# Kernel tuning notes

Measured on AMD Instinct MI355X. Metric: run time of the kernel, lower is better.

## Reference

```python
import math
import jax, jax.numpy as jnp
from jax import lax
import numpy as np

D_MODEL = 1024
BATCH = 4
SEQ = 4096
DEPTH = 1
DEC_BATCH = 32
DEC_SEQ = 4
PAST_LEN = 8192
PAGE_SIZE = 128

HEAD_DIM = 64
NSA_HEADS = 8
NSA_KV_HEADS = 2
NSA_GROUP = NSA_HEADS // NSA_KV_HEADS
CMP_LEN = 32
CMP_STRIDE = 16
CMP_RATIO = CMP_LEN // CMP_STRIDE
CMP_HIDDEN = 64
SLC_BLOCK = 64
SLC_RATIO = SLC_BLOCK // CMP_STRIDE
N_SELECT = 16
WINDOW = 512
Q_BLOCK = 128
N_KV_SLOTS = 6
GLA_HEADS = 4
GLA_DK = 64
GLA_DV = 128
GLA_LOWRANK = 16
GLA_NORMALIZER = 16.0
GLA_CHUNK = 32
N_BUCKETS = 32
MAX_DISTANCE = 128
D_FF = ((8 * D_MODEL + 767) // 768) * 256
D_PLE = 256
EPS = 1e-6
NEG_INF = -1e30
FORCED_SCORE = 1e9

NSA_Q_DIM = NSA_HEADS * HEAD_DIM
NSA_KV_DIM = N_KV_SLOTS * NSA_KV_HEADS * HEAD_DIM
NSA_GATE_DIM = 3 * NSA_HEADS
GLA_QK_DIM = GLA_HEADS * GLA_DK
GLA_V_DIM = GLA_HEADS * GLA_DV
MIX_WIDTH = NSA_Q_DIM + GLA_V_DIM
IN_SPLITS = (NSA_Q_DIM, NSA_KV_DIM, NSA_GATE_DIM, GLA_QK_DIM, GLA_QK_DIM, GLA_V_DIM, GLA_LOWRANK, GLA_V_DIM)
IN_DIM = sum(IN_SPLITS)


def rmsnorm(x, g):
    xf = x.astype(jnp.float32)
    xf = xf * lax.rsqrt(jnp.mean(xf * xf, axis=-1, keepdims=True) + EPS)
    return xf.astype(x.dtype) * g


def t5_bucket(dist):
    n = jnp.maximum(dist, 0)
    max_exact = N_BUCKETS // 2
    nf = jnp.maximum(n, 1).astype(jnp.float32)
    large = max_exact + (jnp.log(nf / max_exact) / math.log(MAX_DISTANCE / max_exact)
                         * (N_BUCKETS - max_exact)).astype(jnp.int32)
    large = jnp.minimum(large, N_BUCKETS - 1)
    return jnp.where(n < max_exact, n, large)


def split_projection(xn, w_in):
    B, T, _ = xn.shape
    offs = np.cumsum(IN_SPLITS)[:-1].tolist()
    q_n, kv, gt, q_g, k_g, v_g, lr, g_g = jnp.split(xn @ w_in, offs, axis=-1)
    q_n = q_n.reshape(B, T, NSA_KV_HEADS, NSA_GROUP, HEAD_DIM)
    kv = kv.reshape(B, T, N_KV_SLOTS, NSA_KV_HEADS, HEAD_DIM)
    gt = jax.nn.sigmoid(gt).reshape(B, T, 3, NSA_KV_HEADS, NSA_GROUP, 1)
    q_g = q_g.reshape(B, T, GLA_HEADS, GLA_DK) * (GLA_DK ** -0.5)
    k_g = k_g.reshape(B, T, GLA_HEADS, GLA_DK)
    v_g = v_g.reshape(B, T, GLA_HEADS, GLA_DV)
    g_g = g_g.reshape(B, T, GLA_HEADS, GLA_DV)
    return q_n, kv, gt, q_g, k_g, v_g, lr, g_g


def compress_rows(rows, pe, w1, w2):
    B, T, G, HD = rows.shape
    nb = T // CMP_STRIDE
    sub = rows[:, :nb * CMP_STRIDE].reshape(B, nb, CMP_STRIDE, G, HD)
    pe_r = pe.reshape(CMP_RATIO, CMP_STRIDE, HD)
    w1_r = w1.reshape(CMP_RATIO, CMP_STRIDE, HD, CMP_HIDDEN)
    n_cmp = nb - CMP_RATIO + 1
    h = sum(jnp.einsum('bnsgd,sdh->bngh', sub[:, j:j + n_cmp] + pe_r[j][:, None, :], w1_r[j])
            for j in range(CMP_RATIO))
    return jnp.einsum('bngh,hd->bngd', jax.nn.gelu(h), w2)


def nsa_query_block(q, pos, k_cmp, v_cmp, k_slc, v_slc, rel_bias):
    B, Q, G, R, _ = q.shape
    scale = HEAD_DIM ** -0.5
    n_cmp = k_cmp.shape[1]
    n_slc = k_slc.shape[2]
    blk_end = jnp.arange(n_cmp, dtype=jnp.int32) * CMP_STRIDE + (CMP_LEN - 1)
    dist_c = pos[:, None] - blk_end[None, :]
    vis_c = (dist_c >= 0)[None, :, :, None, None]
    bias_c = rel_bias[t5_bucket(dist_c)].reshape(Q, n_cmp, G, R)
    s_c = jnp.einsum('bqgrd,bngd->bqngr', q, k_cmp).astype(jnp.float32) * scale + bias_c
    p_c = jax.nn.softmax(jnp.where(vis_c, s_c, NEG_INF), axis=2) * vis_c
    o_cmp = jnp.einsum('bqngr,bngd->bqgrd', p_c.astype(v_cmp.dtype), v_cmp)
    imp = jnp.swapaxes(p_c.sum(-1), 2, 3)
    lead = CMP_RATIO - 1
    total = SLC_RATIO * n_slc + lead
    imp = jnp.pad(imp, ((0, 0), (0, 0), (0, 0), (lead, total - lead - n_cmp)))
    span = SLC_RATIO * (n_slc - 1) + 1
    imp_slc = sum(imp[..., m - n + lead: m - n + lead + span: SLC_RATIO]
                  for m in range(SLC_RATIO) for n in range(CMP_RATIO))
    blk = jnp.arange(n_slc, dtype=jnp.int32)[None, :]
    cur = (pos // SLC_BLOCK)[:, None]
    vis_s = blk * SLC_BLOCK <= pos[:, None]
    forced = (blk == 0) | (blk == cur) | (blk == cur - 1)
    score = jnp.where(forced[None, :, None], FORCED_SCORE,
                      jnp.where(vis_s[None, :, None], imp_slc, -1.0))
    n_sel = min(N_SELECT, n_slc)
    _, idx = lax.top_k(score, n_sel)
    b_idx = jnp.arange(B)[:, None, None, None]
    g_idx = jnp.arange(G)[None, None, :, None]
    n_keys = n_sel * SLC_BLOCK
    ks = k_slc[b_idx, g_idx, idx].reshape(B, Q, G, n_keys, HEAD_DIM)
    vs = v_slc[b_idx, g_idx, idx].reshape(B, Q, G, n_keys, HEAD_DIM)
    key_pos = (idx[..., None] * SLC_BLOCK + jnp.arange(SLC_BLOCK, dtype=jnp.int32)).reshape(B, Q, G, n_keys)
    dist_s = pos[None, :, None, None] - key_pos
    table_g = rel_bias.reshape(N_BUCKETS, G, R).transpose(1, 0, 2)
    bias_s = table_g[g_idx, t5_bucket(dist_s)]
    s_s = jnp.einsum('bqgrd,bqgkd->bqgkr', q, ks).astype(jnp.float32) * scale + bias_s
    p_s = jax.nn.softmax(jnp.where((dist_s >= 0)[..., None], s_s, NEG_INF), axis=3)
    o_slc = jnp.einsum('bqgkr,bqgkd->bqgrd', p_s.astype(vs.dtype), vs)
    return o_cmp, o_slc


def nsa_global(q, pos, rows, cmp_pe, cmp_w1, cmp_w2, rel_bias, q_block):
    B, T = rows.shape[:2]
    k_cmp = compress_rows(rows[:, :, 0], cmp_pe[0], cmp_w1[0], cmp_w2[0])
    v_cmp = compress_rows(rows[:, :, 1], cmp_pe[1], cmp_w1[1], cmp_w2[1])
    n_slc = -(-T // SLC_BLOCK)
    slc = jnp.pad(rows[:, :, 2:4], ((0, 0), (0, n_slc * SLC_BLOCK - T), (0, 0), (0, 0), (0, 0)))
    slc = slc.reshape(B, n_slc, SLC_BLOCK, 2, NSA_KV_HEADS, HEAD_DIM).transpose(3, 0, 4, 1, 2, 5)
    Q = q.shape[1]
    nqb = Q // q_block
    qb = jnp.swapaxes(q.reshape(B, nqb, q_block, NSA_KV_HEADS, NSA_GROUP, HEAD_DIM), 0, 1)
    pb = pos.reshape(nqb, q_block)
    o_cmp, o_slc = lax.map(
        lambda a: nsa_query_block(a[0], a[1], k_cmp, v_cmp, slc[0], slc[1], rel_bias), (qb, pb))
    o_cmp = jnp.swapaxes(o_cmp, 0, 1).reshape(B, Q, NSA_KV_HEADS, NSA_GROUP, HEAD_DIM)
    o_slc = jnp.swapaxes(o_slc, 0, 1).reshape(B, Q, NSA_KV_HEADS, NSA_GROUP, HEAD_DIM)
    return o_cmp, o_slc


def window_attend(q, k, v, q_pos, k_pos, rel_bias):
    B, N, Q, G, R, _ = q.shape
    K = k.shape[2]
    dist = q_pos[:, :, None] - k_pos[:, None, :]
    valid = ((dist >= 0) & (dist < WINDOW) & (k_pos[:, None, :] >= 0))[None, :, :, :, None, None]
    bias = rel_bias[t5_bucket(dist)].reshape(N, Q, K, G, R)
    s = jnp.einsum('bnqgrd,bnkgd->bnqkgr', q, k).astype(jnp.float32) * (HEAD_DIM ** -0.5) + bias
    p = jax.nn.softmax(jnp.where(valid, s, NEG_INF), axis=3)
    return jnp.einsum('bnqkgr,bnkgd->bnqgrd', p.astype(v.dtype), v)


def gla_chunked(q, k, v, log_a, s0):
    B, T, H, _ = q.shape
    DV = v.shape[-1]
    C = min(GLA_CHUNK, T)
    nc = -(-T // C)
    pad = nc * C - T

    def blocks(a):
        a = jnp.pad(a.astype(jnp.float32), ((0, 0), (0, pad), (0, 0), (0, 0)))
        return jnp.swapaxes(a.reshape(B, nc, C, H, a.shape[-1]), 0, 1)

    causal = jnp.tril(jnp.ones((C, C), dtype=bool))

    def step(S, blk):
        qc, kc, vc, ac = blk
        b = jnp.cumsum(ac, axis=1)
        qe = qc * jnp.exp(b)
        ke = kc * jnp.exp(-b)
        att = jnp.where(causal, jnp.einsum('bihd,bjhd->bhij', qe, ke), 0.0)
        o = jnp.einsum('bhij,bjhv->bihv', att, vc) + jnp.einsum('bihd,bhdv->bihv', qe, S)
        b_last = b[:, -1]
        kd = kc * jnp.exp(b_last[:, None] - b)
        S = S * jnp.exp(b_last)[..., None] + jnp.einsum('bjhd,bjhv->bhdv', kd, vc)
        return S, o

    S, o = lax.scan(step, s0.astype(jnp.float32), (blocks(q), blocks(k), blocks(v), blocks(log_a)))
    o = jnp.swapaxes(o, 0, 1).reshape(B, nc * C, H, DV)[:, :T]
    return o, S


def gla_branch(q_g, k_g, v_g, lr, w_gk, b_gk, s0):
    B, T = q_g.shape[:2]
    log_a = jax.nn.log_sigmoid((lr @ w_gk + b_gk).astype(jnp.float32)) / GLA_NORMALIZER
    o, S = gla_chunked(q_g, k_g, v_g, log_a.reshape(B, T, GLA_HEADS, GLA_DK), s0)
    return o.astype(q_g.dtype), S


def mixer_output(o_cmp, o_slc, o_win, gates, o_gla, g_gla, gla_norm, w_o):
    B, T = o_cmp.shape[:2]
    o_nsa = (gates[:, :, 0] * o_cmp + gates[:, :, 1] * o_slc + gates[:, :, 2] * o_win).reshape(B, T, NSA_Q_DIM)
    o_g = (rmsnorm(o_gla, gla_norm) * jax.nn.silu(g_gla)).reshape(B, T, GLA_V_DIM)
    return jnp.concatenate([o_nsa, o_g], axis=-1) @ w_o


def mix_prompt(xn, w_in, cmp_pe, cmp_w1, cmp_w2, w_gk, b_gk, gla_norm, w_o, rel_bias):
    B, T, _ = xn.shape
    q_n, kv, gates, q_g, k_g, v_g, lr, g_g = split_projection(xn, w_in)
    pos = jnp.arange(T, dtype=jnp.int32)
    o_cmp, o_slc = nsa_global(q_n, pos, kv[:, :, :4], cmp_pe, cmp_w1, cmp_w2, rel_bias, min(Q_BLOCK, T))
    nb = T // Q_BLOCK
    nwb = WINDOW // Q_BLOCK
    wk = jnp.pad(kv[:, :, 4:], ((0, 0), (nwb * Q_BLOCK, 0), (0, 0), (0, 0), (0, 0)))
    wk = wk.reshape(B, nb + nwb, Q_BLOCK, 2, NSA_KV_HEADS, HEAD_DIM)
    band = jnp.concatenate([wk[:, j:j + nb] for j in range(nwb + 1)], axis=2)
    k_pos = (jnp.arange(nb, dtype=jnp.int32)[:, None] - nwb) * Q_BLOCK + jnp.arange((nwb + 1) * Q_BLOCK, dtype=jnp.int32)[None, :]
    o_win = window_attend(q_n.reshape(B, nb, Q_BLOCK, NSA_KV_HEADS, NSA_GROUP, HEAD_DIM),
                          band[:, :, :, 0], band[:, :, :, 1], pos.reshape(nb, Q_BLOCK), k_pos, rel_bias)
    o_win = o_win.reshape(B, T, NSA_KV_HEADS, NSA_GROUP, HEAD_DIM)
    s0 = jnp.zeros((B, GLA_HEADS, GLA_DK, GLA_DV), jnp.float32)
    o_gla, s_new = gla_branch(q_g, k_g, v_g, lr, w_gk, b_gk, s0)
    out = mixer_output(o_cmp, o_slc, o_win, gates, o_gla, g_g, gla_norm, w_o)
# ... rest of the reference not shown
```

## Files before the change

kernel.hip:

```cpp
#include <hip/hip_runtime.h>
#include <cstdio>
#include <cstdint>

constexpr int DM = 1024, TP = 16384, TS = 128, MTOT = TP + TS, MPAD = 16640, SEQ = 4096, NBATCH = 4, DBATCH = 32, DSEQ = 4, PAST = 8192;
constexpr int NPROJ = 3072, DFF = 2816, DPLE = 256, NGU = 2 * DFF;
constexpr int C_QN = 0, C_KV = 512, C_WIN = 1024, C_GT = 1280, C_QG = 1304, C_KG = 1560, C_VG = 1816, C_LR = 2328, C_GG = 2344, NIN = 2856;
constexpr float EPS = 1e-6f;
constexpr size_t O_Y = 0, O_KV = (size_t)MTOT * 1024, O_WINP = O_KV + (size_t)MTOT * 512, O_WINS = O_WINP + 4 * 512 * 256,
                 O_GLAP = O_WINS + (size_t)32 * 512 * 256, O_GLAS = O_GLAP + 4 * 4 * 64 * 128, O_END = O_GLAS + (size_t)32 * 4 * 64 * 128;
namespace pg8 {
#define PG8_LAS __attribute__((address_space(3)))
typedef unsigned short bf16_t;
typedef short bf16x8 __attribute__((ext_vector_type(8)));
typedef float f32x4 __attribute__((ext_vector_type(4)));
typedef unsigned u32x4 __attribute__((ext_vector_type(4)));
constexpr int BM = 256, BK = 64, HALF = 128, HTB = HALF * BK * 2  , STAGE_BYTES = 8 * HTB, NXCD = 8, WGM = 8;

__host__ __device__ __forceinline__ int lds_byte(int r, int c) { const int st = (r >> 4) * 2 + (c >> 5), rr = r & 15, cc = c & 31, ob = rr * 64 + cc * 2; return st * 1024 + (ob ^ (((ob >> 9) & 1) << 5)); }
__host__ __device__ __forceinline__ void stage_rc(int b, int& R, int& C) { const int st = b / 1024, sb = b % 1024, swz = sb ^ (((sb >> 9) & 1) << 5); R = (st >> 1) * 16 + swz / 64; C = (st & 1) * 32 + (swz % 64) / 2; }
__host__ __device__ __forceinline__ int perm32(int rho) { const int n = rho >> 4, i = rho & 15; return 8 * (i >> 2) + 4 * n + (i & 3); }

struct Unit { int pm, pn; };
struct Gemm { const bf16_t* A; const bf16_t* Bt; int M, N, K; };

struct StaticOrder {
    int nM, nN, nwg, G, c;
    __host__ __device__ void init(int M, int N, int G_, int c_) { nM = M / BM; nN = N / BM; nwg = nM * nN; G = G_; c = c_; }
    __host__ __device__ bool next(int i, Unit& u) const {
        const long L = (long)i * G + c; if (L >= nwg) return false;
        int wgid = (int)L; { const int q = nwg / NXCD, r = nwg % NXCD, xcd = wgid % NXCD, off = wgid / NXCD; wgid = (xcd < r ? xcd * (q + 1) : r * (q + 1) + (xcd - r) * q) + off; }
        const int nig = WGM * nN, gid = wgid / nig, fm = gid * WGM, gsz = (nM - fm) < WGM ? (nM - fm) : WGM;
        u.pm = fm + ((wgid % nig) % gsz); u.pn = (wgid % nig) / gsz; return true;
    }
    __device__ __forceinline__ void a_ready(const Unit&) const {}
    __device__ __forceinline__ void done(const Unit&) const {}
};

__device__ __forceinline__ unsigned cvt_pk_bf16(float lo, float hi) { unsigned r; asm volatile("v_cvt_pk_bf16_f32 %0, %1, %2" : "=v"(r) : "v"(lo), "v"(hi)); return r; }

__device__ __forceinline__ u32x4 pack8(const f32x4 v0, const f32x4 v1) { u32x4 w; w.x = cvt_pk_bf16(v0[0], v0[1]); w.y = cvt_pk_bf16(v0[2], v0[3]); w.z = cvt_pk_bf16(v1[0], v1[1]); w.w = cvt_pk_bf16(v1[2], v1[3]); return w; }

struct EpiInProj {
    static constexpr bool PERM = true, AFTER_DRAIN = false;
    bf16_t* proj; float* out;
    __device__ __forceinline__ void operator()(const f32x4 (&acc)[2][2][4][2], const Unit& u, int wr, int wc, int fr, int fq) const {
        const int row0 = u.pm * BM + wr * 64 + fr, colb = u.pn * BM + wc * 32 + 8 * fq;
        const float sc = (u.pn < 2) ? 0.125f : 1.0f;
#pragma unroll
        for (int ai = 0; ai < 2; ++ai)
#pragma unroll
            for (int m = 0; m < 4; ++m) {
                const int r = row0 + ai * HALF + m * 16;
                if (r < MTOT) {
#pragma unroll
                    for (int bj = 0; bj < 2; ++bj) {
                        const int c = colb + bj * HALF;
                        const f32x4 v0 = acc[ai][bj][m][0] * sc, v1 = acc[ai][bj][m][1] * sc;
                        *(u32x4*)(proj + (size_t)r * NPROJ + c) = pack8(v0, v1);
                        if (u.pn == 2 || u.pn == 3) { float* o = out + O_KV + (size_t)r * 512 + (c - C_KV); *(f32x4*)o = v0; *(f32x4*)(o + 4) = v1; }
                        if (u.pn == 4) {
                            const int cc = c - C_WIN; float* o = nullptr;
                            if (r < TP) { const int pos = r & (SEQ - 1), b = r >> 12; if (pos >= SEQ - 512) o = out + O_WINP + ((size_t)(b * 512 + pos - (SEQ - 512)) * 256 + cc); }
                            else { const int rs = r - TP, b = rs >> 2, i = rs & 3; o = out + O_WINS + ((size_t)(b * 512 + 508 + i) * 256 + cc); }
                            if (o) { *(f32x4*)o = v0; *(f32x4*)(o + 4) = v1; }
                        }
                    }
                }
            }
    }
};
struct EpiResid {
// ... 159 lines not shown
            const char* a1 = cA + (size_t)(t + 1) * kstep;
            const char* a2 = last ? nA : cA + (size_t)(t + 2) * kstep; const char* b2 = last ? nB : cB + (size_t)(t + 2) * kstep;
            const char* a3 = a2 + kstep; const char* b3 = b2 + kstep;
            if (last && has_next) S.a_ready(nxt);
            if constexpr (SP2) {
            PG8_LDB(B0, 0, 0); PG8_LDB(B1, 0, 1); PG8_SCHED; PG8_LDA(At, 0, 0); PG8_STAGE(PG8_SA(1, 1), a1 + hstep, voffA);
            PG8_WAIT_V(8); PG8_WAIT_L(0); PG8_BAR; PG8_MMA(0, 0, At, B0); PG8_MMA(0, 1, At, B1); PG8_BAR; PG8_SCHED;
            PG8_LDA(At, 0, 1); PG8_STAGE(PG8_SB(0, 0), b2, voffB); PG8_STAGE(PG8_SB(0, 1), b2 + hstep, voffB); PG8_STAGE(PG8_SA(0, 0), a2, voffA);
            PG8_WAIT_V(8); PG8_WAIT_L(0); PG8_BAR; PG8_MMA(1, 0, At, B0); PG8_MMA(1, 1, At, B1); PG8_BAR; PG8_SCHED;
            PG8_LDB(B0, 1, 0); PG8_LDB(B1, 1, 1); PG8_SCHED; PG8_LDA(At, 1, 0); PG8_STAGE(PG8_SA(0, 1), a2 + hstep, voffA);
            PG8_WAIT_V(8); PG8_WAIT_L(0); PG8_BAR; PG8_MMA(0, 0, At, B0); PG8_MMA(0, 1, At, B1); PG8_BAR; PG8_SCHED;
            PG8_LDA(At, 1, 1); PG8_STAGE(PG8_SB(1, 0), b3, voffB); PG8_STAGE(PG8_SB(1, 1), b3 + hstep, voffB); PG8_STAGE(PG8_SA(1, 0), a3, voffA);
            PG8_WAIT_V(8); PG8_WAIT_L(0); PG8_BAR; PG8_MMA(1, 0, At, B0); PG8_MMA(1, 1, At, B1); PG8_BAR; PG8_SCHED;
            } else {
            PG8_LDB(B0, 0, 0); PG8_SCHED; PG8_LDA(At, 0, 0); PG8_STAGE(PG8_SA(1, 1), a1 + hstep, voffA);
            PG8_WAIT_L(8); PG8_BAR; PG8_WAIT_L(0); PG8_MMA(0, 0, At, B0); PG8_BAR; PG8_SCHED;
            PG8_LDB(B1, 0, 1); PG8_STAGE(PG8_SB(0, 0), b2, voffB);
            PG8_BAR; PG8_WAIT_L(0); PG8_MMA(0, 1, At, B1); PG8_BAR;
            PG8_LDA(At, 0, 1); PG8_STAGE(PG8_SA(0, 0), a2, voffA);
            PG8_BAR; PG8_WAIT_L(0); PG8_MMA(1, 0, At, B0); PG8_BAR; PG8_SCHED;
            PG8_STAGE(PG8_SB(0, 1), b2 + hstep, voffB);
            PG8_WAIT_V(6); PG8_BAR; PG8_MMA(1, 1, At, B1); PG8_BAR;
            PG8_LDB(B0, 1, 0); PG8_SCHED; PG8_LDA(At, 1, 0); PG8_STAGE(PG8_SA(0, 1), a2 + hstep, voffA);
            PG8_WAIT_L(8); PG8_BAR; PG8_WAIT_L(0); PG8_MMA(0, 0, At, B0); PG8_BAR; PG8_SCHED;
            PG8_LDB(B1, 1, 1); PG8_STAGE(PG8_SB(1, 0), b3, voffB);
            PG8_BAR; PG8_WAIT_L(0); PG8_MMA(0, 1, At, B1); PG8_BAR;
            PG8_LDA(At, 1, 1); PG8_STAGE(PG8_SA(1, 0), a3, voffA);
            PG8_BAR; PG8_WAIT_L(0); PG8_MMA(1, 0, At, B0); PG8_BAR; PG8_SCHED;
            PG8_STAGE(PG8_SB(1, 1), b3 + hstep, voffB);
            PG8_WAIT_V(6); PG8_BAR; PG8_MMA(1, 1, At, B1); PG8_BAR;
            }
        }
        if constexpr (ALIGN_EPI) { if (wr == 0) PG8_BAR; }
        if constexpr (!Epi::AFTER_DRAIN) { E(acc, cur, wr, wc, fr, fq); S.done(cur); }
        if (!has_next) break;
#pragma unroll
        for (int a = 0; a < 2; ++a)
#pragma unroll
            for (int b = 0; b < 2; ++b)
#pragma unroll
                for (int m = 0; m < 4; ++m)
#pragma unroll
                    for (int n = 0; n < 2; ++n) acc[a][b][m][n] = (f32x4){0.f, 0.f, 0.f, 0.f};
        cur = nxt; cA = nA; cB = nB; ++ui;
        if constexpr (ALIGN_EPI) { if (wr == 1) PG8_BAR; }
    }
    PG8_WAIT_V(0);
    if constexpr (!ALIGN_EPI) { if (wr == 0) PG8_BAR; }
    PG8_BAR;
    if constexpr (Epi::AFTER_DRAIN) { E.fused(acc, cur, wr, wc, fr, fq, lds, wid, lane); S.done(cur); }
#undef PG8_SA
#undef PG8_SB
#undef PG8_STAGE
#undef PG8_LDA
#undef PG8_LDB
#undef PG8_MMA
#undef PG8_WAIT_V
#undef PG8_WAIT_L
#undef PG8_BAR
#undef PG8_SCHED
}
}


#define GAS __attribute__((address_space(1)))
#define LAS __attribute__((address_space(3)))
typedef unsigned short bf16;
// ... 94 lines not shown
    asm volatile("s_waitcnt vmcnt(0)" ::: "memory");
    __syncthreads();
    if (tid == 0) {
        unsigned* bar = b.bar;
        __builtin_amdgcn_s_waitcnt(0);
        unsigned nloc = b.st[0], nx = b.st[1];
        if (nloc == 0u) { xcd_barrier_complete(bar, b.x, nloc, nx); b.st[0] = nloc; b.st[1] = nx; }
        const unsigned old = xb_add(&bar[XB_XSUB(b.x)], 1u);
        const unsigned gen = old / nloc;
        if (old + 1u == (gen + 1u) * nloc) {
            __builtin_amdgcn_fence(__ATOMIC_RELEASE, "agent");
            asm volatile("s_waitcnt vmcnt(0)" ::: "memory");
            const unsigned og = xb_add(&bar[XB_TOP], 1u);
            const unsigned tg = og / nx;
            if (og + 1u == (tg + 1u) * nx) xb_add(&bar[XB_TOPGEN], 1u);
            else XB_SPIN(xb_ld(&bar[XB_TOPGEN]) == tg, bar);
            __builtin_amdgcn_fence(__ATOMIC_ACQUIRE, "agent");
            xb_add(&bar[XB_XGEN(b.x)], 1u);
            asm volatile("s_waitcnt vmcnt(0)" ::: "memory");
        } else {
            XB_SPIN(xb_ld(&bar[XB_XGEN(b.x)]) == gen, bar);
            __builtin_amdgcn_fence(__ATOMIC_ACQUIRE, "agent");
            asm volatile("s_waitcnt vmcnt(0)" ::: "memory");
        }
    }
    __syncthreads();
}

struct Args { const float* in[26]; float* out; unsigned char* ws; int ph_lo, ph_hi; };
struct Frame {
    LAS unsigned char* lds;
    int tid, lane, wave, vcu, G;
};
__device__ __forceinline__ int hw_lane() { int l; asm volatile("v_mbcnt_lo_u32_b32 %0, -1, 0\n\tv_mbcnt_hi_u32_b32 %0, -1, %0" : "=v"(l)); return l; }
__device__ __forceinline__ int opaque(int x) { asm volatile("" : "+v"(x)); return x; }
__device__ __forceinline__ float wave_sum(float v) {
#pragma unroll
    for (int o = 1; o < 64; o <<= 1) v += __shfl_xor(v, o);
    return v;
}
__device__ __forceinline__ void p0_tr_item(const float* W, int ldw, int K, int nsrc, int nblk, bf16* WT, int mode, const float* kscale, LAS float* scr, int item, int lane) {
    const int kb = item / nblk, nb = item % nblk, k0 = 64 * kb, n0 = 32 * nb;
    const int nn = n0 + (lane & 31);
#pragma unroll 16
    for (int i = 0; i < 32; ++i) { const int kk = 2 * i + (lane >> 5); float v = 0.f; if (nn < nsrc) { v = W[(size_t)(k0 + kk) * ldw + nn]; if (kscale) v *= kscale[k0 + kk]; } scr[kk * 33 + (lane & 31)] = v; }
    LDS_WAIT(); asm volatile("" ::: "memory");
    const int c = lane & 7;
#pragma unroll
    for (int j = 0; j < 4; ++j) { const int n = (lane >> 3) + 8 * j; const LAS float* s = scr + (8 * c) * 33 + n;
        v4u o; o.x = pk2(s[0 * 33], s[1 * 33]); o.y = pk2(s[2 * 33], s[3 * 33]); o.z = pk2(s[4 * 33], s[5 * 33]); o.w = pk2(s[6 * 33], s[7 * 33]);
        const int ng = n0 + n; const int drow = (mode == 0) ? ng : (256 * (ng >> 7) + (ng & 127) + (mode == 2 ? 128 : 0));
        *(GAS v4u*)(WT + (size_t)drow * K + k0 + 8 * c) = o; }
    LDS_WAIT(); asm volatile("" ::: "memory");
}
__device__ __forceinline__ void rms_row_to_bf16(const float* xrow, const float* g, bf16* orow, int lane) {
    const GAS f32x4* xr = (const GAS f32x4*)xrow + lane; const GAS f32x4* gr = (const GAS f32x4*)g + lane;
    f32x4 v[4]; float s = 0.f;
#pragma unroll
    for (int j = 0; j < 4; ++j) { v[j] = xr[64 * j]; s += (v[j].x * v[j].x + v[j].y * v[j].y) + (v[j].z * v[j].z + v[j].w * v[j].w); }
    const float rstd = 1.0f / sqrtf(wave_sum(s) * (1.f / DM) + EPS);
    GAS unsigned long long* o8 = (GAS unsigned long long*)orow + lane;
#pragma unroll
    for (int j = 0; j < 4; ++j) { const f32x4 gg = gr[64 * j];
        o8[64 * j] = (unsigned long long)pk2(v[j].x * rstd * gg.x, v[j].y * rstd * gg.y) | ((unsigned long long)pk2(v[j].z * rstd * gg.z, v[j].w * rstd * gg.w) << 32); }
}
__device__ __forceinline__ void p0_prologue(const Frame& F, const Args& A) {
    unsigned char* ws = A.ws;
// ... 146 lines not shown
        const float mn = fmaxf(m, tm), mu0 = (mn == -INFINITY) ? 0.f : mn;
        const float alpha = __builtin_amdgcn_exp2f(m - mu0);
#pragma unroll
        for (int r = 0; r < 16; ++r) { o[0][r] *= alpha; o[1][r] *= alpha; }
        lh *= alpha; m = mn;
    }
    const float mu = (m == -INFINITY) ? 0.f : m;
#pragma unroll
    for (int r = 0; r < 16; ++r) { a0[r] = __builtin_amdgcn_exp2f(a0[r] - mu); a1[r] = __builtin_amdgcn_exp2f(a1[r] - mu); }
    attn_pv(vbA, 0, L, a0, o); attn_pv(vbA, 1, L, a1, o);
#pragma unroll
    for (int r = 0; r < 16; ++r) { b0[r] = __builtin_amdgcn_exp2f(b0[r] - mu); b1[r] = __builtin_amdgcn_exp2f(b1[r] - mu); }
    lh += (sum16(a0) + sum16(a1)) + (sum16(b0) + sum16(b1));
    attn_pv(vbB, 0, L, b0, o); attn_pv(vbB, 1, L, b1, o);
}
#define KEYIDX(hf, reg, h) (32 * (hf) + ((reg) & 3) + 8 * ((reg) >> 2) + 4 * (h))
__device__ __forceinline__ void score_far(f32x16& t0, f32x16& t1, float cb) {
#pragma unroll
    for (int r = 0; r < 16; ++r) { t0[r] = fmaf(t0[r], LOG2E, cb); t1[r] = fmaf(t1[r], LOG2E, cb); }
}
__device__ __forceinline__ void score_near1(f32x16& t, int hf, int h, LAS const float* lut, int hd, int dbase, int dstep, int dmax, int klim, bool colok) {
#pragma unroll
    for (int r = 0; r < 16; ++r) {
        const int ki = KEYIDX(hf, r, h); const int dist = dbase - dstep * ki; const int di = dist < 0 ? 0 : (dist > 127 ? 127 : dist); const float bv = lut[di * 8 + hd];
        const bool ok = colok && dist >= 0 && dist < dmax && ki < klim; const float v = fmaf(t[r], LOG2E, bv); t[r] = ok ? v : -INFINITY; }
}
__device__ __forceinline__ void score_near(f32x16& t0, f32x16& t1, int h, LAS const float* lut, int hd, int dbase, int dstep, int dmax, int klim, bool colok) {
    score_near1(t0, 0, h, lut, hd, dbase, dstep, dmax, klim, colok);
    __builtin_amdgcn_sched_barrier(0);
    score_near1(t1, 1, h, lut, hd, dbase, dstep, dmax, klim, colok);
    __builtin_amdgcn_sched_barrier(0);
}

__device__ __forceinline__ void win_unit(const Frame& F, const Args& A, LAS unsigned char* sh, int b, int g, int qb) {
    const bf16* PROJ = (const bf16*)(A.ws + WS_PROJ);
    const int lane = hw_lane(), w = F.wave, tid = w * 64 + lane;
    const AttnLane L = attn_lane(lane);
    const int tq = 64 * qb + 8 * w + (L.r32 >> 2), hd = g * 4 + (L.r32 & 3);
    const size_t tokq = (size_t)b * SEQ + tq;
    bf16x8 qf[4];
#pragma unroll
    for (int ks = 0; ks < 4; ++ks) qf[ks] = *(const bf16x8*)(PROJ + tokq * NPROJ + C_QN + hd * 64 + 16 * ks + 8 * L.h);
    LAS const float* lut = (LAS const float*)(sh + AT_LUT);
    const float bfar = lut[127 * 8 + hd];
    const int kt0 = qb >= 8 ? qb - 8 : 0, nt = qb - kt0 + 1;
    const int srow = tid >> 3, sch = tid & 7;
    const bf16* ksrc = PROJ + ((size_t)b * SEQ + srow) * NPROJ + C_WIN + g * 64 + sch * 8;
    v4u kr, vr;
#define WIN_LOAD(i) do { kr = *(const v4u*)(ksrc + (size_t)(64 * (kt0 + (i))) * NPROJ); vr = *(const v4u*)(ksrc + (size_t)(64 * (kt0 + (i))) * NPROJ + 128); } while (0)
#define WIN_SCORE(T0, T1, kt) do { if ((kt) <= qb - 3 && (kt) >= qb - 7) score_far(T0, T1, bfar); else score_near(T0, T1, L.h, lut, hd, tq - 64 * (kt), 1, 512, 64, true); } while (0)
    WIN_LOAD(0);
    __syncthreads();
    attn_commit(sh, sh + 8192, tid, kr, vr);
    if (nt > 1) { WIN_LOAD(1); attn_commit(sh + 16384, sh + 16384 + 8192, tid, kr, vr); }
    __syncthreads();
    float m = -INFINITY, l = 0.f; f32x16 o[2]; o[0] = f32x16{}; o[1] = f32x16{};
    f32x16 c0 = attn_qk(sh, 0, L, qf), c1 = attn_qk(sh, 1, L, qf), n0, n1;
    WIN_SCORE(c0, c1, kt0);
    int s_cur = 0, s_nxt = 16384, s_fill = 32768;
#define WIN_STEP(i, C0, C1, N0, N1) do { \
        if ((i) + 2 < nt) WIN_LOAD((i) + 2); \
        if ((i) + 1 < nt) { N0 = attn_qk(sh + s_nxt, 0, L, qf); N1 = attn_qk(sh + s_nxt, 1, L, qf); } \
        attn_softmax_pv(sh + s_cur + 8192, L, C0, C1, m, l, o); \
        if ((i) + 1 < nt) WIN_SCORE(N0, N1, kt0 + (i) + 1); \
        if ((i) + 2 < nt) attn_commit(sh + s_fill, sh + s_fill + 8192, tid, kr, vr); \
        __syncthreads(); \
        { const int t_ = s_cur; s_cur = s_nxt; s_nxt = s_fill; s_fill = t_; } } while (0)
#pragma unroll 1
    for (int i = 0; i < nt; i += 2) {
        WIN_STEP(i, c0, c1, n0, n1);
        if (i + 1 < nt) WIN_STEP(i + 1, n0, n1, c0, c1);
    }
#undef WIN_STEP
#undef WIN_LOAD
#undef WIN_SCORE
    const float rl = __builtin_amdgcn_rcpf(xsum32(l));
    bf16* dst = (bf16*)(A.ws + WS_OWIN) + tokq * 512 + hd * 64;
#pragma unroll
    for (int dt = 0; dt < 2; ++dt)
#pragma unroll
        for (int rq = 0; rq < 4; ++rq) { v2u wv; wv.x = cvtpk(o[dt][4 * rq] * rl, o[dt][4 * rq + 1] * rl); wv.y = cvtpk(o[dt][4 * rq + 2] * rl, o[dt][4 * rq + 3] * rl);
            *(v2u*)(dst + 32 * dt + 8 * rq + 4 * L.h) = wv; }
}

__device__ __forceinline__ void nsa_unit(const Frame& F, const Args& A, LAS unsigned char* sh, int b, int g, int qb) {
    const bf16* PROJ = (const bf16*)(A.ws + WS_PROJ);
    const int lane = hw_lane(), w = F.wave, tid = w * 64 + lane;
    const AttnLane L = attn_lane(lane);
    const int qloc = 8 * w + (L.r32 >> 2);
    const int tq = 64 * qb + qloc, hd = g * 4 + (L.r32 & 3);
    const size_t tokq = (size_t)b * SEQ + tq;
    bf16x8 qf[4];
#pragma unroll
    for (int ks = 0; ks < 4; ++ks) qf[ks] = *(const bf16x8*)(PROJ + tokq * NPROJ + C_QN + hd * 64 + 16 * ks + 8 * L.h);
#define NSA_LOADQ() do {} while (0)
    LAS const float* lut = (LAS const float*)(sh + AT_LUT);
    const float bfar = lut[127 * 8 + hd];
    LAS float* impA = (LAS float*)(sh + AT_IMPA); LAS float* impB = (LAS float*)(sh + AT_IMPB);
    LAS unsigned long long* selm = (LAS unsigned long long*)(sh + AT_SEL);
    const int srow = tid >> 3, sch = tid & 7;
    v4u kr, vr;
    const int nct = (4 * qb + 3 + 63) >> 6;
    const bf16* kcs = (const bf16*)(A.ws + WS_KCP) + ((size_t)(b * 256 + srow) * 2 + g) * 64 + sch * 8;
    const bf16* vcs = (const bf16*)(A.ws + WS_VCP) + ((size_t)(b * 256 + srow) * 2 + g) * 64 + sch * 8;
    __syncthreads();
    for (int e = tid; e < 64 * 65; e += NWAVES * 64) { impA[e] = 0.f; impB[e] = 0.f; }
    float mc = -INFINITY, lc = 0.f;
#pragma unroll 1
    for (int pass = 0; pass < 2; ++pass) {
        kr = *(const v4u*)(kcs); vr = *(const v4u*)(vcs);
// ... 583 lines not shown
    for (int k = 0; k < 16; ++k) so[(16 * cg + k) * 128 + dv] = S[k];
    __syncthreads();
    { const int t = tid >> 7; of[t * 128 + dv] = (op[(0 * 4 + t) * 128 + dv] + op[(1 * 4 + t) * 128 + dv]) + (op[(2 * 4 + t) * 128 + dv] + op[(3 * 4 + t) * 128 + dv]); }
    __syncthreads();
    { const int t = tid >> 7; float ss = 0.f;
      for (int k = 0; k < 128; ++k) { const float v = of[t * 128 + k]; ss += v * v; }
      const float rstd = 1.0f / sqrtf(ss * (1.0f / 128.0f) + EPS); const size_t tok = (size_t)TP + b * 4 + t;
      const float gv = bf2f(PROJ[tok * NPROJ + C_GG + hh * 128 + dv]);
      const float y = of[t * 128 + dv] * rstd * A.in[15][dv] * gv * __builtin_amdgcn_rcpf(1.0f + __expf(-gv));
      ((bf16*)(A.ws + WS_MIX))[tok * 1024 + 512 + hh * 128 + dv] = (bf16)f2bf(y); }
}

#ifdef PROBE_PHASE
#define PREP(k) ((PROBE_PHASE) == (k) ? 2 : 1)
#else
#define PREP(k) 1
#endif
__device__ __forceinline__ void phase2(const Frame& F, const Args& A) {
    LAS unsigned char* sh = F.lds;
#ifndef SKIP_CMP
    _Pragma("unroll 1") for (int rep = 0; rep < PREP(21); ++rep) cmp_phase(F, A, sh);
#endif
    #ifndef SKIP_GLAL
    _Pragma("unroll 1") for (int rep = 0; rep < PREP(22); ++rep) for (int u = F.vcu; u < 256; u += F.G) gla_local(F, A, sh, u);
#endif
    #ifndef SKIP_GLAS
    _Pragma("unroll 1") for (int rep = 0; rep < PREP(24); ++rep) for (int u = F.vcu; u < 128; u += F.G) gla_sample(F, A, sh, u);
#endif
    __syncthreads();
    attn_fill_lut((LAS float*)(sh + AT_LUT), A.in[24], F.tid);
    __syncthreads();
    _Pragma("unroll 1") for (int rep = 0; rep < PREP(23); ++rep) for (int p = F.vcu; p < 256; p += F.G) { const int bg = p >> 5, s = p & 31;
#ifndef SKIP_WIN
 win_unit(F, A, sh, bg >> 1, bg & 1, 63 - s); win_unit(F, A, sh, bg >> 1, bg & 1, s);
#endif
 }
}
__device__ __forceinline__ void phase3(const Frame& F, const Args& A) {
    LAS unsigned char* sh = F.lds;
    #ifndef SKIP_GLAO
    _Pragma("unroll 1") for (int rep = 0; rep < PREP(31); ++rep) for (int u = F.vcu; u < 256; u += F.G) gla_out(F, A, sh, u);
#endif
    __syncthreads();
    attn_fill_lut((LAS float*)(sh + AT_LUT), A.in[24], F.tid);
    __syncthreads();
    { gu32* qh = (gu32*)(A.ws + WS_CTL) + CW_Q3 + 64 * (F.vcu >> 5); LAS int* slot = (LAS int*)(sh + HI_Q);
      const int bg = (F.vcu >> 5) & 7;
      for (;;) {
          __syncthreads();
          if (F.wave == 0 && hw_lane() == 0) *slot = (int)__hip_atomic_fetch_add(qh, 1u, __ATOMIC_RELAXED, __HIP_MEMORY_SCOPE_AGENT);
          __syncthreads();
          const int idx = *slot;
          if (idx >= 72 * PREP(33)) break;
          const int k = idx % 72;
          if (k < 8) {
#ifndef SKIP_SAMP
              const int u = bg * 8 + k; samp_unit(F, A, sh, u >> 1, u & 1);
#endif
          } else {
#ifndef SKIP_NSA
              nsa_unit(F, A, sh, bg >> 1, bg & 1, 71 - k);
#endif
          }
      } }
}

template <class Epi>
// ... 62 lines not shown
    F.G = gridDim.x; { const int bx = blockIdx.x; F.vcu = (F.G % 8 == 0) ? (bx % 8) * (F.G / 8) + bx / 8 : bx; }
    int lo, hi; unsigned char* ws;
    { const Args a0 = load_args(); lo = a0.ph_lo; hi = a0.ph_hi; ws = a0.ws; }
    gu32* ctl = (gu32*)(ws + WS_CTL);
    volatile LAS unsigned* MISC = (volatile LAS unsigned*)(F.lds + MISC_OFF);
    for (int u = F.tid; u < (LDS_BYTES - RING_BYTES) / 4; u += NWAVES * 64) ((LAS unsigned*)(F.lds + RING_BYTES))[u] = 0u;
    __syncthreads();
    const bool multi = (hi - lo) > 1;
    XcdBarrier bar; bar.bar = (unsigned*)(ctl + CW_BAR); bar.x = 0; bar.st = nullptr;
    if (multi) bar = xcd_barrier_post((unsigned*)(ctl + CW_BAR), MISC + 8, F.tid);
#define IN(k) (lo <= (k) && (k) < hi)
#ifdef PROBE_PHASE
#define NREP(k) ((PROBE_PHASE) == (k) ? 2 : 1)
#else
#define NREP(k) 1
#endif
    float* dummy_rowss = (float*)(ws + WS_END);
#define SEAM(k) do { if (IN(k) && IN((k) + 1)) { F.lane = hw_lane(); F.tid = F.wave * 64 + F.lane; xcd_barrier(bar, F.tid); } } while (0)
#define REFRESH() do { F.lane = hw_lane(); F.tid = F.wave * 64 + F.lane; } while (0)

    if (IN(0)) { REFRESH(); const Args args = load_args(); _Pragma("unroll 1") for (int rep = 0; rep < NREP(0); ++rep) { __syncthreads(); p0_prologue(F, args); } } SEAM(0);
    if (IN(1)) { REFRESH(); const Args args = load_args(); unsigned char* ws = args.ws;
        pg8::Gemm g{(const pg8::bf16_t*)(ws + WS_XN), (const pg8::bf16_t*)(ws + WS_WIN), TP, NPROJ, 1024}; pg8::StaticOrder S; S.init(TP, NPROJ, F.G, (int)blockIdx.x);
        pg8::EpiInProj E{(pg8::bf16_t*)(ws + WS_PROJ), args.out};
        _Pragma("unroll 1") for (int rep = 0; rep < NREP(1); ++rep) pg8::gemm_phase<pg8::EpiInProj, pg8::StaticOrder, true, true>(F.lds, g, S, E, F.tid);
        skinny_phase(F, (const bf16*)(ws + WS_XN), 1024, (const bf16*)(ws + WS_WIN), 1024, (NIN + 15) / 16, SkInProj{(bf16*)(ws + WS_PROJ), args.out});
    } SEAM(1);
    if (IN(2)) { REFRESH(); const Args args = load_args(); phase2(F, args); } SEAM(2);
    if (IN(3)) { REFRESH(); const Args args = load_args(); phase3(F, args); } SEAM(3);
    if (IN(4)) { REFRESH(); const Args args = load_args(); unsigned char* ws = args.ws; float* rowss1 = (float*)(ws + WS_ROWSS);
        { pg8::Gemm g{(const pg8::bf16_t*)(ws + WS_MIX), (const pg8::bf16_t*)(ws + WS_WO), TP, 1024, 1024}; pg8::StaticOrder S; S.init(TP, 1024, F.G, (int)blockIdx.x);
          _Pragma("unroll 1") for (int rep = 0; rep < NREP(4); ++rep) { pg8::EpiResid E{args.in[0], args.in[1], (float*)(ws + WS_H1), (pg8::bf16_t*)(ws + WS_H1B), rep ? dummy_rowss : rowss1};
          pg8::gemm_phase<pg8::EpiResid, pg8::StaticOrder, true, true>(F.lds, g, S, E, F.tid); } }
        { pg8::Gemm g{(const pg8::bf16_t*)(ws + WS_PPLE), (const pg8::bf16_t*)(ws + WS_WPLE), TP, 1024, 256}; pg8::StaticOrder S; S.init(TP, 1024, F.G, (int)blockIdx.x);
          pg8::EpiBf E{(pg8::bf16_t*)(ws + WS_PLEB), 1024};
          _Pragma("unroll 1") for (int rep = 0; rep < NREP(41); ++rep) pg8::gemm_phase<pg8::EpiBf, pg8::StaticOrder, true, true>(F.lds, g, S, E, F.tid); }
        skinny_phase(F, (const bf16*)(ws + WS_MIX), 1024, (const bf16*)(ws + WS_WO), 1024, 64, SkResid{args.in[1], (float*)(ws + WS_H1), (bf16*)(ws + WS_H1B), rowss1});
        skinny_phase(F, (const bf16*)(ws + WS_PPLE), 256, (const bf16*)(ws + WS_WPLE), 256, 64, SkBf{(bf16*)(ws + WS_PLEB), 1024});
    } SEAM(4);
    if (IN(5)) { REFRESH(); const Args args = load_args(); unsigned char* ws = args.ws; float* rowss1 = (float*)(ws + WS_ROWSS);
        pg8::Gemm g{(const pg8::bf16_t*)(ws + WS_H1B), (const pg8::bf16_t*)(ws + WS_WGU), MPAD, NGU, 1024}; pg8::StaticOrder S; S.init(MPAD, NGU, F.G, (int)blockIdx.x);
        pg8::EpiGateUp E{(pg8::bf16_t*)(ws + WS_ACT), rowss1};
        _Pragma("unroll 1") for (int rep = 0; rep < NREP(5); ++rep) pg8::gemm_phase<pg8::EpiGateUp, pg8::StaticOrder, true, true>(F.lds, g, S, E, F.tid);
    } SEAM(5);
    if (IN(6)) { REFRESH(); const Args args = load_args(); unsigned char* ws = args.ws; float* rowss2 = (float*)(ws + WS_ROWSS) + MPAD;
        pg8::Gemm g{(const pg8::bf16_t*)(ws + WS_ACT), (const pg8::bf16_t*)(ws + WS_WDN), TP, 1024, DFF}; pg8::StaticOrder S; S.init(TP, 1024, F.G, (int)blockIdx.x);
        _Pragma("unroll 1") for (int rep = 0; rep < NREP(6); ++rep) { pg8::EpiResid E{(const float*)(ws + WS_H1), (const float*)(ws + WS_H1) + (size_t)TP * 1024, (float*)(ws + WS_H2), (pg8::bf16_t*)(ws + WS_H2B), rep ? dummy_rowss : rowss2};
        pg8::gemm_phase<pg8::EpiResid, pg8::StaticOrder, true, true>(F.lds, g, S, E, F.tid); }
        skinny_phase(F, (const bf16*)(ws + WS_ACT), DFF, (const bf16*)(ws + WS_WDN), DFF, 64, SkResid{(const float*)(ws + WS_H1) + (size_t)TP * 1024, (float*)(ws + WS_H2), (bf16*)(ws + WS_H2B), rowss2});
    } SEAM(6);
    if (IN(7)) { REFRESH(); const Args args = load_args(); unsigned char* ws = args.ws; float* rowss2 = (float*)(ws + WS_ROWSS) + MPAD; float* rowss3 = rowss2 + MPAD;
        pg8::Gemm g{(const pg8::bf16_t*)(ws + WS_H2B), (const pg8::bf16_t*)(ws + WS_WPG), TP, 1024, 1024}; pg8::StaticOrder S; S.init(TP, 1024, F.G, (int)blockIdx.x);
        _Pragma("unroll 1") for (int rep = 0; rep < NREP(7); ++rep) { pg8::EpiPleGate E{(const float*)(ws + WS_H2), (const pg8::bf16_t*)(ws + WS_PLEB), rowss2, args.out + O_Y, rep ? dummy_rowss : rowss3};
        pg8::gemm_phase<pg8::EpiPleGate, pg8::StaticOrder, true, true>(F.lds, g, S, E, F.tid); }
        skinny_phase(F, (const bf16*)(ws + WS_H2B), 1024, (const bf16*)(ws + WS_WPG), 1024, 64, SkPleGate{(const float*)(ws + WS_H2), (const bf16*)(ws + WS_PLEB), rowss2, args.out + O_Y, rowss3});
    } SEAM(7);
    if (IN(8)) { REFRESH(); const Args args = load_args(); unsigned char* ws = args.ws; float* rowss3 = (float*)(ws + WS_ROWSS) + 2 * MPAD;
        const int gw = F.vcu * NWAVES + F.wave, NGW = F.G * NWAVES; const GAS f32x4* gr = (const GAS f32x4*)args.in[25] + F.lane;
        for (int m = gw; m < MTOT; m += NGW) { GAS f32x4* yr = (GAS f32x4*)(args.out + O_Y + (size_t)m * 1024) + F.lane; const float rstd = 1.0f / sqrtf(rowss3[m] * (1.0f / 1024.0f) + EPS);
#pragma unroll
            for (int j = 0; j < 4; ++j) { const f32x4 v = yr[64 * j], gg = gr[64 * j]; yr[64 * j] = (f32x4){v.x * rstd * gg.x, v.y * rstd * gg.y, v.z * rstd * gg.z, v.w * rstd * gg.w}; } }
    }
#undef IN
#undef SEAM
#undef REFRESH
}

extern "C" void kernel_launch(void* const* d_in, const int* in_sizes, int n_in, void* d_out, int out_size, void* d_ws, size_t ws_size, hipStream_t stream) {
    static int grid = 0;
    if (grid == 0) {
        if (n_in != 26 || (size_t)out_size != O_END || ws_size < WS_END + (1u << 20)) { fprintf(stderr, "kernel_launch: unexpected shapes: n_in %d out %d ws %zu\n", n_in, out_size, ws_size); grid = -1; return; }
        int dev = 0, cus = 0, per_cu = 0;
        if (hipGetDevice(&dev) != hipSuccess || hipDeviceGetAttribute(&cus, hipDeviceAttributeMultiprocessorCount, dev) != hipSuccess) { grid = -1; return; }
        if (hipFuncSetAttribute((const void*)mega_fwd, hipFuncAttributeMaxDynamicSharedMemorySize, LDS_BYTES) != hipSuccess) { fprintf(stderr, "kernel_launch: hipFuncSetAttribute failed\n"); grid = -1; return; }
        if (hipOccupancyMaxActiveBlocksPerMultiprocessor(&per_cu, (const void*)mega_fwd, NWAVES * 64, LDS_BYTES) != hipSuccess || per_cu < 1) { fprintf(stderr, "kernel_launch: occupancy query says %d blocks per CU\n", per_cu); grid = -1; return; }
        (void)hipGetLastError();
        grid = cus;
    }
    if (grid < 0) return;
    (void)hipMemsetAsync((char*)d_ws + WS_CTL, 0, CTL_ZERO_BYTES, stream);
    Args a{};
    for (int i = 0; i < 26; ++i) a.in[i] = (const float*)d_in[i];
    a.out = (float*)d_out; a.ws = (unsigned char*)d_ws;
#ifndef N_LAUNCH_SPLIT
    a.ph_lo = 0; a.ph_hi = 9;
    hipLaunchKernelGGL(mega_fwd, dim3(grid), dim3(NWAVES * 64), LDS_BYTES, stream, a);
#else
    for (int p = 0; p < 9; ++p) { a.ph_lo = p; a.ph_hi = p + 1; hipLaunchKernelGGL(mega_fwd, dim3(grid), dim3(NWAVES * 64), LDS_BYTES, stream, a); }
#endif
}
```

Before: 1.167 ms.

## Run PLE projection GEMM on idle CUs in the gate-up tail

The PLE projection GEMM moves out of phase 4 into phase 5. There it runs after the gate/up GEMM, taking work units only on blocks whose index is at least the first idle slot of the last partial wave, so it fills the tail where some CUs would otherwise sit idle. The epilogue now recomputes fr/fq from the hardware lane ID. A templated win_unit variant path is added for debug experiments, and it stays off unless WIN_VAR is defined. The workspace size check is raised to give that path a scratch area, which could reject smaller workspaces. The tail-fill GEMM assumes the grid is 256 CUs for the idle calculation.

After: 1.158 ms. Within noise of the previous version (-0.8%).

```diff
diff --git a/kernel.hip b/kernel.hip
--- a/kernel.hip
+++ b/kernel.hip
@@ -8,6 +8,7 @@
 constexpr float EPS = 1e-6f;
 constexpr size_t O_Y = 0, O_KV = (size_t)MTOT * 1024, O_WINP = O_KV + (size_t)MTOT * 512, O_WINS = O_WINP + 4 * 512 * 256,
                  O_GLAP = O_WINS + (size_t)32 * 512 * 256, O_GLAS = O_GLAP + 4 * 4 * 64 * 128, O_END = O_GLAS + (size_t)32 * 4 * 64 * 128;
+__device__ __forceinline__ int hw_lane() { int l; asm volatile("v_mbcnt_lo_u32_b32 %0, -1, 0\n\tv_mbcnt_hi_u32_b32 %0, -1, %0" : "=v"(l)); return l; }
 namespace pg8 {
 #define PG8_LAS __attribute__((address_space(3)))
 typedef unsigned short bf16_t;
@@ -37,6 +38,14 @@
 };
 
 __device__ __forceinline__ unsigned cvt_pk_bf16(float lo, float hi) { unsigned r; asm volatile("v_cvt_pk_bf16_f32 %0, %1, %2" : "=v"(r) : "v"(lo), "v"(hi)); return r; }
+
+struct IdleOrder {
+    StaticOrder so; int c0, n;
+    __host__ __device__ void init(int M, int N, int G_, int c_, int c0_) { c0 = c0_; n = G_ - c0_; so.init(M, N, n > 0 ? n : 1, c_ - c0_); }
+    __host__ __device__ bool next(int i, Unit& u) const { if (so.c < 0 || n <= 0) return false; return so.next(i, u); }
+    __device__ __forceinline__ void a_ready(const Unit&) const {}
+    __device__ __forceinline__ void done(const Unit&) const {}
+};
 
 __device__ __forceinline__ u32x4 pack8(const f32x4 v0, const f32x4 v1) { u32x4 w; w.x = cvt_pk_bf16(v0[0], v0[1]); w.y = cvt_pk_bf16(v0[2], v0[3]); w.z = cvt_pk_bf16(v1[0], v1[1]); w.w = cvt_pk_bf16(v1[2], v1[3]); return w; }
 
@@ -262,7 +271,7 @@
             }
         }
         if constexpr (ALIGN_EPI) { if (wr == 0) PG8_BAR; }
-        if constexpr (!Epi::AFTER_DRAIN) { E(acc, cur, wr, wc, fr, fq); S.done(cur); }
+        if constexpr (!Epi::AFTER_DRAIN) { { const int l_ = ::hw_lane(); E(acc, cur, wr, wc, l_ & 15, l_ >> 4); } S.done(cur); }
         if (!has_next) break;
 #pragma unroll
         for (int a = 0; a < 2; ++a)
@@ -423,7 +432,6 @@
     LAS unsigned char* lds;
     int tid, lane, wave, vcu, G;
 };
-__device__ __forceinline__ int hw_lane() { int l; asm volatile("v_mbcnt_lo_u32_b32 %0, -1, 0\n\tv_mbcnt_hi_u32_b32 %0, -1, %0" : "=v"(l)); return l; }
 __device__ __forceinline__ int opaque(int x) { asm volatile("" : "+v"(x)); return x; }
 __device__ __forceinline__ float wave_sum(float v) {
 #pragma unroll
@@ -636,6 +644,7 @@
     __builtin_amdgcn_sched_barrier(0);
 }
 
+template <int VAR>
 __device__ __forceinline__ void win_unit(const Frame& F, const Args& A, LAS unsigned char* sh, int b, int g, int qb) {
     const bf16* PROJ = (const bf16*)(A.ws + WS_PROJ);
     const int lane = hw_lane(), w = F.wave, tid = w * 64 + lane;
@@ -651,24 +660,26 @@
     const int srow = tid >> 3, sch = tid & 7;
     const bf16* ksrc = PROJ + ((size_t)b * SEQ + srow) * NPROJ + C_WIN + g * 64 + sch * 8;
     v4u kr, vr;
-#define WIN_LOAD(i) do { kr = *(const v4u*)(ksrc + (size_t)(64 * (kt0 + (i))) * NPROJ); vr = *(const v4u*)(ksrc + (size_t)(64 * (kt0 + (i))) * NPROJ + 128); } while (0)
-#define WIN_SCORE(T0, T1, kt) do { if ((kt) <= qb - 3 && (kt) >= qb - 7) score_far(T0, T1, bfar); else score_near(T0, T1, L.h, lut, hd, tq - 64 * (kt), 1, 512, 64, true); } while (0)
+#define WIN_LOAD(i) do { if (VAR != 5) { kr = *(const v4u*)(ksrc + (size_t)(64 * (kt0 + (i))) * NPROJ); vr = *(const v4u*)(ksrc + (size_t)(64 * (kt0 + (i))) * NPROJ + 128); } } while (0)
+#define WIN_SCORE(T0, T1, kt) do { if (VAR == 2) break; if ((kt) <= qb - 3 && (kt) >= qb - 7) score_far(T0, T1, bfar); else score_near(T0, T1, L.h, lut, hd, tq - 64 * (kt), 1, 512, 64, true); } while (0)
     WIN_LOAD(0);
     __syncthreads();
     attn_commit(sh, sh + 8192, tid, kr, vr);
     if (nt > 1) { WIN_LOAD(1); attn_commit(sh + 16384, sh + 16384 + 8192, tid, kr, vr); }
     __syncthreads();
     float m = -INFINITY, l = 0.f; f32x16 o[2]; o[0] = f32x16{}; o[1] = f32x16{};
-    f32x16 c0 = attn_qk(sh, 0, L, qf), c1 = attn_qk(sh, 1, L, qf), n0, n1;
+    f32x16 c0 = attn_qk(sh, 0, L, qf), c1 = attn_qk(sh, 1, L, qf), n0 = c0, n1 = c1;
     WIN_SCORE(c0, c1, kt0);
     int s_cur = 0, s_nxt = 16384, s_fill = 32768;
 #define WIN_STEP(i, C0, C1, N0, N1) do { \
         if ((i) + 2 < nt) WIN_LOAD((i) + 2); \
-        if ((i) + 1 < nt) { N0 = attn_qk(sh + s_nxt, 0, L, qf); N1 = attn_qk(sh + s_nxt, 1, L, qf); } \
-        attn_softmax_pv(sh + s_cur + 8192, L, C0, C1, m, l, o); \
+        if ((i) + 1 < nt && VAR != 4) { N0 = attn_qk(sh + s_nxt, 0, L, qf); N1 = attn_qk(sh + s_nxt, 1, L, qf); } \
+        if (VAR == 2) { attn_pv(sh + s_cur + 8192, 0, L, C0, o); attn_pv(sh + s_cur + 8192, 1, L, C1, o); } \
+        else if (VAR == 3) { float m_ = m, l_ = l; f32x16 od_[2] = {o[0], o[1]}; (void)od_; const float tm_ = xmax32(fmaxf(max16(C0), max16(C1))); m_ = fmaxf(m_, tm_); _Pragma("unroll") for (int r_ = 0; r_ < 16; ++r_) { C0[r_] = __builtin_amdgcn_exp2f(C0[r_] - m_); C1[r_] = __builtin_amdgcn_exp2f(C1[r_] - m_); } l_ += sum16(C0) + sum16(C1); m = m_; l = l_; o[0][0] += C0[3] + C1[5]; } \
+        else attn_softmax_pv(sh + s_cur + 8192, L, C0, C1, m, l, o); \
         if ((i) + 1 < nt) WIN_SCORE(N0, N1, kt0 + (i) + 1); \
-        if ((i) + 2 < nt) attn_commit(sh + s_fill, sh + s_fill + 8192, tid, kr, vr); \
-        __syncthreads(); \
+        if ((i) + 2 < nt && VAR != 5) attn_commit(sh + s_fill, sh + s_fill + 8192, tid, kr, vr); \
+        if (VAR != 5) __syncthreads(); \
         { const int t_ = s_cur; s_cur = s_nxt; s_nxt = s_fill; s_fill = t_; } } while (0)
 #pragma unroll 1
     for (int i = 0; i < nt; i += 2) {
@@ -679,7 +690,7 @@
 #undef WIN_LOAD
 #undef WIN_SCORE
     const float rl = __builtin_amdgcn_rcpf(xsum32(l));
-    bf16* dst = (bf16*)(A.ws + WS_OWIN) + tokq * 512 + hd * 64;
+    bf16* dst = (bf16*)(A.ws + (VAR == 0 ? WS_OWIN : WS_END + (2u << 20))) + tokq * 512 + hd * 64;
 #pragma unroll
     for (int dt = 0; dt < 2; ++dt)
 #pragma unroll
@@ -1329,7 +1340,10 @@
     __syncthreads();
     _Pragma("unroll 1") for (int rep = 0; rep < PREP(23); ++rep) for (int p = F.vcu; p < 256; p += F.G) { const int bg = p >> 5, s = p & 31;
 #ifndef SKIP_WIN
- win_unit(F, A, sh, bg >> 1, bg & 1, 63 - s); win_unit(F, A, sh, bg >> 1, bg & 1, s);
+ win_unit<0>(F, A, sh, bg >> 1, bg & 1, 63 - s); win_unit<0>(F, A, sh, bg >> 1, bg & 1, s);
+#ifdef WIN_VAR
+ win_unit<WIN_VAR>(F, A, sh, bg >> 1, bg & 1, 63 - s); win_unit<WIN_VAR>(F, A, sh, bg >> 1, bg & 1, s);
+#endif
 #endif
  }
 }
@@ -1458,9 +1472,6 @@
         { pg8::Gemm g{(const pg8::bf16_t*)(ws + WS_MIX), (const pg8::bf16_t*)(ws + WS_WO), TP, 1024, 1024}; pg8::StaticOrder S; S.init(TP, 1024, F.G, (int)blockIdx.x);
           _Pragma("unroll 1") for (int rep = 0; rep < NREP(4); ++rep) { pg8::EpiResid E{args.in[0], args.in[1], (float*)(ws + WS_H1), (pg8::bf16_t*)(ws + WS_H1B), rep ? dummy_rowss : rowss1};
           pg8::gemm_phase<pg8::EpiResid, pg8::StaticOrder, true, true>(F.lds, g, S, E, F.tid); } }
-        { pg8::Gemm g{(const pg8::bf16_t*)(ws + WS_PPLE), (const pg8::bf16_t*)(ws + WS_WPLE), TP, 1024, 256}; pg8::StaticOrder S; S.init(TP, 1024, F.G, (int)blockIdx.x);
-          pg8::EpiBf E{(pg8::bf16_t*)(ws + WS_PLEB), 1024};
-          _Pragma("unroll 1") for (int rep = 0; rep < NREP(41); ++rep) pg8::gemm_phase<pg8::EpiBf, pg8::StaticOrder, true, true>(F.lds, g, S, E, F.tid); }
         skinny_phase(F, (const bf16*)(ws + WS_MIX), 1024, (const bf16*)(ws + WS_WO), 1024, 64, SkResid{args.in[1], (float*)(ws + WS_H1), (bf16*)(ws + WS_H1B), rowss1});
         skinny_phase(F, (const bf16*)(ws + WS_PPLE), 256, (const bf16*)(ws + WS_WPLE), 256, 64, SkBf{(bf16*)(ws + WS_PLEB), 1024});
     } SEAM(4);
@@ -1468,6 +1479,11 @@
         pg8::Gemm g{(const pg8::bf16_t*)(ws + WS_H1B), (const pg8::bf16_t*)(ws + WS_WGU), MPAD, NGU, 1024}; pg8::StaticOrder S; S.init(MPAD, NGU, F.G, (int)blockIdx.x);
         pg8::EpiGateUp E{(pg8::bf16_t*)(ws + WS_ACT), rowss1};
         _Pragma("unroll 1") for (int rep = 0; rep < NREP(5); ++rep) pg8::gemm_phase<pg8::EpiGateUp, pg8::StaticOrder, true, true>(F.lds, g, S, E, F.tid);
+        { constexpr int NU5 = (MPAD / 256) * (NGU / 256); const int first_idle = NU5 - (NU5 / 256) * 256;
+          pg8::Gemm g2{(const pg8::bf16_t*)(ws + WS_PPLE), (const pg8::bf16_t*)(ws + WS_WPLE), TP, 1024, 256}; pg8::IdleOrder S2; S2.init(TP, 1024, F.G, (int)blockIdx.x, first_idle);
+          pg8::EpiBf E2{(pg8::bf16_t*)(ws + WS_PLEB), 1024};
+          REFRESH();
+          pg8::gemm_phase<pg8::EpiBf, pg8::IdleOrder, true, true>(F.lds, g2, S2, E2, F.tid); }
     } SEAM(5);
     if (IN(6)) { REFRESH(); const Args args = load_args(); unsigned char* ws = args.ws; float* rowss2 = (float*)(ws + WS_ROWSS) + MPAD;
         pg8::Gemm g{(const pg8::bf16_t*)(ws + WS_ACT), (const pg8::bf16_t*)(ws + WS_WDN), TP, 1024, DFF}; pg8::StaticOrder S; S.init(TP, 1024, F.G, (int)blockIdx.x);
@@ -1495,7 +1511,7 @@
 extern "C" void kernel_launch(void* const* d_in, const int* in_sizes, int n_in, void* d_out, int out_size, void* d_ws, size_t ws_size, hipStream_t stream) {
     static int grid = 0;
     if (grid == 0) {
-        if (n_in != 26 || (size_t)out_size != O_END || ws_size < WS_END + (1u << 20)) { fprintf(stderr, "kernel_launch: unexpected shapes: n_in %d out %d ws %zu\n", n_in, out_size, ws_size); grid = -1; return; }
+        if (n_in != 26 || (size_t)out_size != O_END || ws_size < WS_END + (32u << 20)) { fprintf(stderr, "kernel_launch: unexpected shapes: n_in %d out %d ws %zu\n", n_in, out_size, ws_size); grid = -1; return; }
         int dev = 0, cus = 0, per_cu = 0;
         if (hipGetDevice(&dev) != hipSuccess || hipDeviceGetAttribute(&cus, hipDeviceAttributeMultiprocessorCount, dev) != hipSuccess) { grid = -1; return; }
         if (hipFuncSetAttribute((const void*)mega_fwd, hipFuncAttributeMaxDynamicSharedMemorySize, LDS_BYTES) != hipSuccess) { fprintf(stderr, "kernel_launch: hipFuncSetAttribute failed\n"); grid = -1; return; }
```
